# Kernel optimization log

Measured on AMD Instinct MI355X. Metric: run time of the kernel, lower is better.

## Reference

```python
"""Hybrid 4-layer causal decoder trunk (YOCO-style dual path).

Layers 0..N_A-1 (mixer A): chunked causal gMLP spatial gating (12 groups x 128 ch)
  in parallel with 4-head cross-attention into 256 memory tokens, then a gated
  ConvFFN (causal depthwise conv width 3 between up-projection and activation).
After the last A layer (incl. its ConvFFN) one shared MLA key/value side is built
  from the residual stream: compressed latent c_kv (KV_RANK) + one decoupled
  rotary key k_rope (ROPE_DIM).
Layers N_A..DEPTH-1 (mixer B): multi-head latent attention (12 heads, own query
  low-rank path and own per-head up-projections applied in absorbed form) over the
  shared c_kv/k_rope, in parallel with memory cross-attention, then ConvFFN.
Final RMSNorm.

Inputs: x (BATCH, SEQ, D_MODEL) f32, mem (BATCH, 256, D_MODEL) f32,
        positions (BATCH, SEQ) int32, plus parameters.
Output: (BATCH, SEQ, D_MODEL).
"""
import jax, jax.numpy as jnp
from jax import lax

D_MODEL = 2048
BATCH = 8
SEQ = 4096
DEPTH = 4

N_A = DEPTH // 2
N_B = DEPTH - N_A
MIX_W = D_MODEL
MEM_HEADS = 4
MEM_HEAD_DIM = 128
MEM_W = MEM_HEADS * MEM_HEAD_DIM
CHUNK = 128
G_HEADS = 12
G_DIM = 128
G_W = G_HEADS * G_DIM
MLA_HEADS = 12
NOPE_DIM = 128
ROPE_DIM = 64
V_DIM = 128
Q_RANK = 512
KV_RANK = 512
Q_BLOCK = 128
ROPE_THETA = 10000.0
D_FF = 5632
CONV_W = 3
EPS = 1e-6


def rmsnorm(x, g):
    x32 = x.astype(jnp.float32)
    y = x32 * lax.rsqrt(jnp.mean(x32 * x32, axis=-1, keepdims=True) + EPS)
    return (y * g.astype(jnp.float32)).astype(x.dtype)


def rope_tables(positions, dtype):
    inv = 1.0 / (ROPE_THETA ** (jnp.arange(0, ROPE_DIM, 2, dtype=jnp.float32) / ROPE_DIM))
    ang = positions.astype(jnp.float32)[..., None] * inv
    return jnp.cos(ang).astype(dtype), jnp.sin(ang).astype(dtype)


def apply_rope(x, cos, sin):
    x1, x2 = jnp.split(x, 2, axis=-1)
    return jnp.concatenate([x1 * cos - x2 * sin, x2 * cos + x1 * sin], axis=-1)


def spatial_gating(z_u, z_v, g_v, w_sp, b_sp):
    """gMLP SGU: u * (W_s norm(v) + b), W_s causal within 128-position chunks."""
    B, S, _ = z_u.shape
    u = jax.nn.gelu(z_u, approximate=False)
    v = rmsnorm(jax.nn.gelu(z_v, approximate=False), g_v)
    vb = v.reshape(B, S // CHUNK, CHUNK, G_HEADS, G_DIM)
    w = w_sp * jnp.tril(jnp.ones((CHUNK, CHUNK), w_sp.dtype))
    sv = jnp.einsum('gts,bnsgc->bntgc', w, vb) + b_sp.T[None, None, :, :, None]
    return u * sv.reshape(B, S, G_W)


def mla_attention(q_lat, g_q_lat, w_uq, w_uk, w_uv, c_kv, k_rope, cos, sin):
    """Causal MLA over shared latent c_kv (B,S,KV_RANK) and rotary key k_rope (B,S,ROPE_DIM)."""
    B, S, _ = q_lat.shape
    q = (rmsnorm(q_lat, g_q_lat) @ w_uq).reshape(B, S, MLA_HEADS, NOPE_DIM + ROPE_DIM)
    q_nope = q[..., :NOPE_DIM]
    q_rope = apply_rope(q[..., NOPE_DIM:], cos[:, :, None, :], sin[:, :, None, :])
    n_blk = S // Q_BLOCK
    scale = (NOPE_DIM + ROPE_DIM) ** -0.5
    k_pos = jnp.arange(S)

    def to_blocks(t):
        return jnp.moveaxis(t.reshape(B, n_blk, Q_BLOCK, *t.shape[2:]), 1, 0)

    def block(args):
        qn, qr, i = args
        qa = jnp.einsum('bqhn,rhn->bqhr', qn, w_uk)
        s = (jnp.einsum('bqhr,bkr->bhqk', qa, c_kv)
             + jnp.einsum('bqhp,bkp->bhqk', qr, k_rope)).astype(jnp.float32) * scale
        q_pos = i * Q_BLOCK + jnp.arange(Q_BLOCK)
        s = jnp.where(k_pos[None, :] <= q_pos[:, None], s, -jnp.inf)
        p = jax.nn.softmax(s, axis=-1).astype(c_kv.dtype)
        o_lat = jnp.einsum('bhqk,bkr->bqhr', p, c_kv)
        return jnp.einsum('bqhr,rhv->bqhv', o_lat, w_uv)

    o = lax.map(block, (to_blocks(q_nope), to_blocks(q_rope), jnp.arange(n_blk)))
    return jnp.moveaxis(o, 0, 1).reshape(B, S, MLA_HEADS * V_DIM)


def memory_attention(q_m, mem, g_mem, w_mem_kv):
    """4-head cross-attention from every position into the memory tokens."""
    B, S, _ = q_m.shape
    M = mem.shape[1]
    q = q_m.reshape(B, S, MEM_HEADS, MEM_HEAD_DIM)
    kv = rmsnorm(mem, g_mem) @ w_mem_kv
    k = kv[..., :MEM_W].reshape(B, M, MEM_HEADS, MEM_HEAD_DIM)
    v = kv[..., MEM_W:].reshape(B, M, MEM_HEADS, MEM_HEAD_DIM)
    s = jnp.einsum('bshd,bmhd->bhsm', q, k).astype(jnp.float32) * (MEM_HEAD_DIM ** -0.5)
    p = jax.nn.softmax(s, axis=-1).astype(v.dtype)
    return jnp.einsum('bhsm,bmhd->bshd', p, v).reshape(B, S, MEM_W)


def conv_ffn(h, w_up, cw, cb, w_down):
    """Gated MLP with causal depthwise conv (width 3) between up-projection and SiLU gate."""
    S = h.shape[1]
    a = h @ w_up
    ap = jnp.pad(a, ((0, 0), (CONV_W - 1, 0), (0, 0)))
    c = sum(ap[:, k:k + S] * cw[k] for k in range(CONV_W)) + cb
    gate, val = c[..., :D_FF], c[..., D_FF:]
    return (jax.nn.silu(gate) * val) @ w_down


def setup_inputs(seed: int = 0) -> dict:
    key = jax.random.key(seed)
    ks = jax.random.split(key, 26)

    def nrm(k, shape, scale):
        return jax.random.normal(k, shape, jnp.float32) * scale

    def gain(k, shape):
        return 1.0 + 0.05 * jax.random.normal(k, shape, jnp.float32)

    D = D_MODEL
    return {
        "x": nrm(ks[0], (BATCH, SEQ, D), 1.0),
        "mem": nrm(ks[1], (BATCH, 256, D), 1.0),
        "positions": (jnp.arange(SEQ, dtype=jnp.int32)[None, :]
                      + jax.random.randint(ks[2], (BATCH, 1), 0, 1024, dtype=jnp.int32)),
        "g_mix": gain(ks[3], (DEPTH, D)),
        "g_ffn": gain(ks[4], (DEPTH, D)),
        "g_final": gain(ks[5], (D,)),
        "w_in_a": nrm(ks[6], (N_A, D, 2 * G_W + MEM_W), D ** -0.5),
        "g_v": gain(ks[7], (N_A, G_W)),
        "w_sp": nrm(ks[8], (N_A, G_HEADS, CHUNK, CHUNK), CHUNK ** -0.5),
        "b_sp": 1.0 + 0.1 * jax.random.normal(ks[9], (N_A, G_HEADS, CHUNK), jnp.float32),
        "g_kv": gain(ks[10], (D,)),
        "w_kv_a": nrm(ks[11], (D, KV_RANK + ROPE_DIM), D ** -0.5),
        "g_kv_lat": gain(ks[12], (KV_RANK,)),
        "w_in_b": nrm(ks[13], (N_B, D, Q_RANK + MEM_W), D ** -0.5),
        "g_q_lat": gain(ks[14], (N_B, Q_RANK)),
        "w_uq": nrm(ks[15], (N_B, Q_RANK, MLA_HEADS * (NOPE_DIM + ROPE_DIM)), Q_RANK ** -0.5),
        "w_uk": nrm(ks[16], (N_B, KV_RANK, MLA_HEADS, NOPE_DIM), KV_RANK ** -0.5),
        "w_uv": nrm(ks[17], (N_B, KV_RANK, MLA_HEADS, V_DIM), KV_RANK ** -0.5),
        "g_mem": gain(ks[18], (DEPTH, D)),
        "w_mem_kv": nrm(ks[19], (DEPTH, D, 2 * MEM_W), D ** -0.5),
        "w_out": nrm(ks[20], (DEPTH, MIX_W, D), MIX_W ** -0.5),
        "w_ffn_up": nrm(ks[21], (DEPTH, D, 2 * D_FF), D ** -0.5),
        "conv_w": nrm(ks[22], (DEPTH, CONV_W, 2 * D_FF), CONV_W ** -0.5),
        "conv_b": nrm(ks[23], (DEPTH, 2 * D_FF), 0.01),
        "w_ffn_down": nrm(ks[24], (DEPTH, D_FF, D), D_FF ** -0.5),
    }


def reference(x, mem, positions, g_mix, g_ffn, g_final, w_in_a, g_v, w_sp, b_sp,
              g_kv, w_kv_a, g_kv_lat, w_in_b, g_q_lat, w_uq, w_uk, w_uv,
              g_mem, w_mem_kv, w_out, w_ffn_up, conv_w, conv_b, w_ffn_down):
    cos, sin = rope_tables(positions, x.dtype)
    c_kv = None
    k_rope = None
    for l in range(DEPTH):
        if l == N_A:
            kv = rmsnorm(x, g_kv) @ w_kv_a
            c_kv = rmsnorm(kv[..., :KV_RANK], g_kv_lat)
            k_rope = apply_rope(kv[..., KV_RANK:], cos, sin)
        h = rmsnorm(x, g_mix[l])
        if l < N_A:
            z = h @ w_in_a[l]
            main = spatial_gating(z[..., :G_W], z[..., G_W:2 * G_W], g_v[l], w_sp[l], b_sp[l])
            q_m = z[..., 2 * G_W:]
        else:
            j = l - N_A
            z = h @ w_in_b[j]
            main = mla_attention(z[..., :Q_RANK], g_q_lat[j], w_uq[j], w_uk[j], w_uv[j],
                                 c_kv, k_rope, cos, sin)
            q_m = z[..., Q_RANK:]
        mo = memory_attention(q_m, mem, g_mem[l], w_mem_kv[l])
        x = x + jnp.concatenate([main, mo], axis=-1) @ w_out[l]
        x = x + conv_ffn(rmsnorm(x, g_ffn[l]), w_ffn_up[l], conv_w[l], conv_b[l], w_ffn_down[l])
    return rmsnorm(x, g_final)
```

## Files before the change

kernel.hip:

```cpp
#include <hip/hip_runtime.h>
#include <hip/hip_cooperative_groups.h>
#include <cstdio>
#include <cstring>
namespace cg = cooperative_groups;

#define LAS __attribute__((address_space(3)))
typedef unsigned short bf16_t;
typedef short bf16x8 __attribute__((ext_vector_type(8)));
typedef short s16x4 __attribute__((ext_vector_type(4)));
typedef float f32x4 __attribute__((ext_vector_type(4)));
typedef float f32x2 __attribute__((ext_vector_type(2)));
typedef float f32x16 __attribute__((ext_vector_type(16)));
typedef unsigned u32x4 __attribute__((ext_vector_type(4)));
typedef unsigned u32x2 __attribute__((ext_vector_type(2)));

constexpr int DM = 2048, NB = 8, SEQ = 4096, MTOK = NB * SEQ, NMEM = 256, MMEM = NB * NMEM;
constexpr int GW = 1536, ZA_W = 3584, ZB_W = 1024, QW = 2304, KVW = 768, DFF = 5632, DFF2 = 11264;
constexpr float EPS = 1e-6f;
constexpr float LOG2E = 1.4426950408889634f;
constexpr float SC_MEM = 0.08838834764831845f * LOG2E;
constexpr float SC_MLA = 0.07216878364870323f * LOG2E;

constexpr size_t MiB = 1u << 20;
constexpr size_t WS_RS = 1 * MiB;
constexpr size_t WS_CS = 2 * MiB;
constexpr size_t WS_MEMB = 10 * MiB;
constexpr size_t WS_MEMK = 18 * MiB;
constexpr size_t WS_MEMVT = 26 * MiB;
constexpr size_t WS_W = 34 * MiB;
constexpr size_t WS_XB = 396 * MiB;
constexpr size_t WS_KVB = 524 * MiB;
constexpr size_t WS_KN = 572 * MiB;
constexpr size_t WS_VT = 668 * MiB;
constexpr size_t WS_HALO = 764 * MiB;
constexpr size_t WS_R = 852 * MiB;
constexpr size_t WS_CAT = WS_R + 224 * MiB;
constexpr size_t WS_Q = WS_R + 64 * MiB;
constexpr size_t WS_END = 1204 * MiB;

typedef __bf16 bf16x2_t __attribute__((ext_vector_type(2)));
__device__ __forceinline__ unsigned cvt_pk_bf16(float lo, float hi) { const f32x2 v = {lo, hi}; const bf16x2_t b = __builtin_convertvector(v, bf16x2_t); return __builtin_bit_cast(unsigned, b); }
__device__ __forceinline__ float wave_sum(float v) {
#pragma unroll
  for (int o = 1; o < 64; o <<= 1) v += __shfl_xor(v, o);
  return v;
}
__device__ __forceinline__ f32x2 gelu_pk(f32x2 v) {
  const f32x2 av = __builtin_elementwise_abs(v), d = av * 0.2316418882f + 1.0f;
  f32x2 t; t.x = __builtin_amdgcn_rcpf(d.x); t.y = __builtin_amdgcn_rcpf(d.y);
  f32x2 q = t * 0.5307027145f + (-0.7265760135f); q = q * t + 0.7107068705f; q = q * t + (-0.142248368f); q = q * t + 0.127414796f; q = q * t;
  const f32x2 s = (v * v) * (-0.72134752044f);
  f32x2 e; e.x = __builtin_amdgcn_exp2f(s.x); e.y = __builtin_amdgcn_exp2f(s.y);
  const f32x2 m = v * (q * e), r = v - m;
  f32x2 o; o.x = v.x < 0.f ? m.x : r.x; o.y = v.y < 0.f ? m.y : r.y; return o;
}
__device__ __forceinline__ f32x4 gelu4(f32x4 v) { f32x2 a = gelu_pk((f32x2){v[0], v[1]}), b = gelu_pk((f32x2){v[2], v[3]}); return (f32x4){a.x, a.y, b.x, b.y}; }
__device__ __forceinline__ float silu1(float x) { return x * __builtin_amdgcn_rcpf(1.0f + __builtin_amdgcn_exp2f(-x * LOG2E)); }
__device__ __forceinline__ float ror1(float v) { return __builtin_bit_cast(float, __builtin_amdgcn_update_dpp(0, __builtin_bit_cast(int, v), 0x121, 0xf, 0xf, true)); }
__device__ __forceinline__ float ror2(float v) { return __builtin_bit_cast(float, __builtin_amdgcn_update_dpp(0, __builtin_bit_cast(int, v), 0x122, 0xf, 0xf, true)); }
__device__ __forceinline__ float shr1o(float old, float v) { return __builtin_bit_cast(float, __builtin_amdgcn_update_dpp(__builtin_bit_cast(int, old), __builtin_bit_cast(int, v), 0x111, 0xf, 0xf, false)); }
__device__ __forceinline__ float shr2o(float old, float v) { return __builtin_bit_cast(float, __builtin_amdgcn_update_dpp(__builtin_bit_cast(int, old), __builtin_bit_cast(int, v), 0x112, 0xf, 0xf, false)); }
__device__ __forceinline__ f32x4 shr1ov(f32x4 o, f32x4 v) { return (f32x4){shr1o(o[0], v[0]), shr1o(o[1], v[1]), shr1o(o[2], v[2]), shr1o(o[3], v[3])}; }
__device__ __forceinline__ f32x4 shr2ov(f32x4 o, f32x4 v) { return (f32x4){shr2o(o[0], v[0]), shr2o(o[1], v[1]), shr2o(o[2], v[2]), shr2o(o[3], v[3])}; }
__device__ __forceinline__ f32x4 ror1v(f32x4 v) { return (f32x4){ror1(v[0]), ror1(v[1]), ror1(v[2]), ror1(v[3])}; }
// ... 132 lines not shown
    if constexpr (ALIGN_EPI) { if (wr == 1) PG8_BAR; }
  }
  PG8_WAIT_V(0);
  if constexpr (!ALIGN_EPI) { if (wr == 0) PG8_BAR; }
  PG8_BAR;
#undef PG8_SA
#undef PG8_SB
#undef PG8_STAGE
#undef PG8_LDA
#undef PG8_LDB
#undef PG8_MMA
#undef PG8_WAIT_V
#undef PG8_WAIT_L
#undef PG8_BAR
#undef PG8_SCHED
}
}
using pg8::Unit; using pg8::HALF;
typedef f32x4 Acc[2][2][4][2];

struct EpiG {
  static constexpr bool PERM = true, INIT = false;
  bf16_t* O; int ldc;
  const float* rss; float rinvD;
  const float* css; float cinvD;
  int gelu_hi;
  int ss_lo, ss_hi; float* ssacc;
  int rope_mode;
  const f32x2* cs;
  int sc_lo; float sc_val;
  __device__ __forceinline__ void operator()(Acc& acc, const Unit& u, int wr, int wc, int fr, int fq) const {
    const int ct = u.pn * 256;
    const bool do_gelu = ct < gelu_hi, do_ss = (ct >= ss_lo && ct < ss_hi), do_sc = ct >= sc_lo;
    float rsv[2][4];
#pragma unroll
    for (int ai = 0; ai < 2; ++ai)
#pragma unroll
      for (int m = 0; m < 4; ++m) rsv[ai][m] = rss ? rss[u.pm * 256 + ai * HALF + wr * 64 + m * 16 + fr] : 1.0f;
    f32x4 cq[2][2];
#pragma unroll
    for (int bj = 0; bj < 2; ++bj) { const int c0 = ct + bj * HALF + wc * 32 + 8 * fq;
      cq[bj][0] = css ? *(const f32x4*)(css + c0) : (f32x4){1.f, 1.f, 1.f, 1.f}; cq[bj][1] = css ? *(const f32x4*)(css + c0 + 4) : (f32x4){1.f, 1.f, 1.f, 1.f}; }
    if (rss) {
#pragma unroll
      for (int ai = 0; ai < 2; ++ai)
#pragma unroll
        for (int m = 0; m < 4; ++m) rsv[ai][m] = __builtin_amdgcn_rsqf(rsv[ai][m] * rinvD + EPS);
    }
    if (css) {
#pragma unroll
      for (int bj = 0; bj < 2; ++bj)
#pragma unroll
        for (int h = 0; h < 2; ++h)
#pragma unroll
          for (int j = 0; j < 4; ++j) cq[bj][h][j] = __builtin_amdgcn_rsqf(cq[bj][h][j] * cinvD + EPS);
    }
#pragma unroll
    for (int ai = 0; ai < 2; ++ai)
#pragma unroll
      for (int m = 0; m < 4; ++m) {
        const int row = u.pm * 256 + ai * HALF + wr * 64 + m * 16 + fr;
        const float rs = rsv[ai][m];
        float ss = 0.f;
#pragma unroll
        for (int bj = 0; bj < 2; ++bj) {
          const int c0 = ct + bj * HALF + wc * 32 + 8 * fq;
          f32x4 v0 = acc[ai][bj][m][0] * rs, v1 = acc[ai][bj][m][1] * rs;
          if (css) { v0 = v0 * cq[bj][0]; v1 = v1 * cq[bj][1]; }
          if (do_gelu) { v0 = gelu4(v0); v1 = gelu4(v1); }
          if (do_ss) ss += (v0[0] * v0[0] + v0[1] * v0[1]) + (v0[2] * v0[2] + v0[3] * v0[3]) + (v1[0] * v1[0] + v1[1] * v1[1]) + (v1[2] * v1[2] + v1[3] * v1[3]);
          int roff = -1;
          if (rope_mode == 1) { const int d = c0 % 192; if (d >= 128) roff = d - 128; }
          else if (rope_mode == 2) { if (c0 >= 512 && c0 < 576) roff = c0 - 512; }
          if (roff >= 0) {
            const f32x2* t = cs + (size_t)row * 32 + (roff >> 1);
            const f32x2 t0 = t[0], t1 = t[1], t2 = t[2], t3 = t[3];
            f32x4 w0, w1;
            w0[0] = v0[0] * t0.x - v0[1] * t0.y; w0[1] = v0[1] * t0.x + v0[0] * t0.y;
            w0[2] = v0[2] * t1.x - v0[3] * t1.y; w0[3] = v0[3] * t1.x + v0[2] * t1.y;
            w1[0] = v1[0] * t2.x - v1[1] * t2.y; w1[1] = v1[1] * t2.x + v1[0] * t2.y;
            w1[2] = v1[2] * t3.x - v1[3] * t3.y; w1[3] = v1[3] * t3.x + v1[2] * t3.y;
            v0 = w0; v1 = w1;
          }
          if (do_sc) { v0 = v0 * sc_val; v1 = v1 * sc_val; }
          u32x4 w; w.x = cvt_pk_bf16(v0[0], v0[1]); w.y = cvt_pk_bf16(v0[2], v0[3]); w.z = cvt_pk_bf16(v1[0], v1[1]); w.w = cvt_pk_bf16(v1[2], v1[3]);
          *(u32x4*)(O + (size_t)row * ldc + c0) = w;
        }
        if (do_ss) { ss += __shfl_xor(ss, 16); ss += __shfl_xor(ss, 32); if (fq == 0) atomicAdd(ssacc + row, ss); }
      }
  }
};

struct EpiRes {
  static constexpr bool PERM = false, INIT = true;
  const float* xold; float* xnew; bf16_t* xb; float* ssacc;
  __device__ __forceinline__ void init(Acc& acc, const Unit& u, int wr, int wc, int fr, int fq) const {
    const int col0 = u.pn * 256 + wc * 32 + 4 * fq;
#pragma unroll
    for (int ai = 0; ai < 2; ++ai)
#pragma unroll
      for (int bj = 0; bj < 2; ++bj)
#pragma unroll
        for (int m = 0; m < 4; ++m)
#pragma unroll
          for (int n = 0; n < 2; ++n) {
            const int row = u.pm * 256 + ai * HALF + wr * 64 + m * 16 + fr;
            acc[ai][bj][m][n] = *(const f32x4*)(xold + (size_t)row * DM + col0 + bj * HALF + n * 16);
          }
  }
  __device__ __forceinline__ void operator()(Acc& acc, const Unit& u, int wr, int wc, int fr, int fq) const {
    const int col0 = u.pn * 256 + wc * 32 + 4 * fq;
#pragma unroll
    for (int ai = 0; ai < 2; ++ai)
#pragma unroll
      for (int m = 0; m < 4; ++m) {
        const int row = u.pm * 256 + ai * HALF + wr * 64 + m * 16 + fr;
        float ss = 0.f;
#pragma unroll
        for (int bj = 0; bj < 2; ++bj)
#pragma unroll
          for (int n = 0; n < 2; ++n) {
            const size_t off = (size_t)row * DM + col0 + bj * HALF + n * 16;
            const f32x4 v = acc[ai][bj][m][n];
            *(f32x4*)(xnew + off) = v;
            u32x2 w; w.x = cvt_pk_bf16(v[0], v[1]); w.y = cvt_pk_bf16(v[2], v[3]);
            *(u32x2*)(xb + off) = w;
            ss += (v[0] * v[0] + v[1] * v[1]) + (v[2] * v[2] + v[3] * v[3]);
          }
        ss += __shfl_xor(ss, 16); ss += __shfl_xor(ss, 32);
        if (fq == 0) atomicAdd(ssacc + row, ss);
      }
  }
};

struct EpiUp {
  static constexpr bool PERM = true, INIT = false;
  bf16_t* g; float* halo; const float* rss; const float* cw; const float* cb; LAS unsigned char* epl;
  __device__ __forceinline__ void operator()(Acc& acc, const Unit& u, int wr, int wc, int fr, int fq) const {
    const int rowb = u.pm * 256 + wr * 64;
    const int c0 = u.pn * 128 + wc * 32 + 8 * fq;
    float rr[2][4];
#pragma unroll
    for (int ai = 0; ai < 2; ++ai)
#pragma unroll
      for (int m = 0; m < 4; ++m) rr[ai][m] = rss[rowb + ai * HALF + m * 16 + fr];
    LAS unsigned char* wl = epl + (wr * 4 + wc) * 1024;
    { const int lane = fq * 16 + fr, arr = lane >> 3, part = lane & 7, col = u.pn * 128 + wc * 32 + 4 * part;
      const float* sp = ((arr & 3) == 3 ? cb : cw + (size_t)(arr & 3) * DFF2) + (arr >> 2) * DFF + col;
      const f32x4 wv = *(const f32x4*)sp;
      *(LAS f32x4*)(wl + lane * 16) = wv; }
#pragma unroll
    for (int ai = 0; ai < 2; ++ai)
#pragma unroll
      for (int m = 0; m < 4; ++m) {
        const float r = __builtin_amdgcn_rsqf(rr[ai][m] * (1.0f / DM) + EPS);
#pragma unroll
        for (int bj = 0; bj < 2; ++bj)
#pragma unroll
          for (int n = 0; n < 2; ++n) acc[ai][bj][m][n] = acc[ai][bj][m][n] * r;
      }
    asm volatile("s_waitcnt lgkmcnt(0)" ::: "memory");
#pragma unroll
    for (int n = 0; n < 2; ++n) {
      const int cc = c0 + 4 * n;
      const LAS unsigned char* wp = wl + (8 * fq + 4 * n) * 4;
      const f32x4 wg0 = *(const LAS f32x4*)(wp), wg1 = *(const LAS f32x4*)(wp + 128), wg2 = *(const LAS f32x4*)(wp + 256), bg = *(const LAS f32x4*)(wp + 384);
      const f32x4 wv0 = *(const LAS f32x4*)(wp + 512), wv1 = *(const LAS f32x4*)(wp + 640), wv2 = *(const LAS f32x4*)(wp + 768), bv = *(const LAS f32x4*)(wp + 896);
#pragma unroll
// ... 195 lines not shown
  }
  __syncthreads();
}

constexpr int NWD = 27;
struct WDesc { const float* src; const float* scale; bf16_t* dst; int K, Ns, Nd, kind, item0, pad; };
struct Args { const float* in[25]; float* out; unsigned char* ws; WDesc wd[NWD]; int nitems; int pad; };

__device__ __forceinline__ int srccol(int kind, int n) {
  if (kind == 0) return n;
  if (kind == 1) { if (n < 512) return n; if (n < 576) { const int r = n - 512; return 512 + ((r & 1) ? 32 : 0) + (r >> 1); } return -1; }
  if (kind == 2) { const int h = n / 192, d = n - h * 192; if (d < 128) return n; const int r = d - 128; return h * 192 + 128 + ((r & 1) ? 32 : 0) + (r >> 1); }
  { const int t = n >> 8, w = n & 255; return (w >> 7) * DFF + 128 * t + (w & 127); }
}

constexpr int LDS_BYTES = 140 * 1024;
#ifndef ONLY
#define ONLY 0
#endif
#define EN(k) (ONLY == 0 || ONLY == (k))
typedef __attribute__((address_space(4))) const Args CArgs;
#define DERIVE_PTRS(ap) \
  unsigned char* ws = (ap)->ws; \
  float* rsA = (float*)(ws + WS_RS); float* rsB = rsA + MTOK; float* rsV = rsB + MTOK; float* rsQ = rsV + MTOK; float* rsKV = rsQ + MTOK; float* rsM = rsKV + MTOK; \
  f32x2* cs = (f32x2*)(ws + WS_CS); \
  bf16_t* memb = (bf16_t*)(ws + WS_MEMB); bf16_t* memk = (bf16_t*)(ws + WS_MEMK); bf16_t* memvt = (bf16_t*)(ws + WS_MEMVT); \
  bf16_t* xb = (bf16_t*)(ws + WS_XB); bf16_t* kvb = (bf16_t*)(ws + WS_KVB); bf16_t* kn = (bf16_t*)(ws + WS_KN); bf16_t* vT = (bf16_t*)(ws + WS_VT); \
  float* halo = (float*)(ws + WS_HALO); \
  bf16_t* gbuf = (bf16_t*)(ws + WS_R); bf16_t* zbuf = (bf16_t*)(ws + WS_R); bf16_t* cat = (bf16_t*)(ws + WS_CAT); bf16_t* qbuf = (bf16_t*)(ws + WS_Q); \
  const float* x_in = (ap)->in[0]; float* xo = (ap)->out; \
  (void)rsA; (void)rsB; (void)rsV; (void)rsQ; (void)rsKV; (void)rsM; (void)cs; (void)memb; (void)memk; (void)memvt; (void)xb; (void)kvb; (void)kn; (void)vT; (void)halo; (void)gbuf; (void)zbuf; (void)cat; (void)qbuf; (void)x_in; (void)xo;
__global__ void __launch_bounds__(512, 2) yoco_fwd(Args a) {
  extern __shared__ __attribute__((aligned(16))) unsigned char lds_raw[];
  LAS unsigned char* lds = (LAS unsigned char*)lds_raw;
  cg::grid_group grid = cg::this_grid();
  volatile LAS unsigned* xst = (volatile LAS unsigned*)(lds + 131072 + 64);
  if (threadIdx.x < 4) xst[threadIdx.x] = 0u;
  __syncthreads();
#define DERIVE_IDS \
  int tid_o = threadIdx.x; asm volatile("" : "+v"(tid_o)); \
  const int tid = tid_o, lane = tid & 63, wave = __builtin_amdgcn_readfirstlane(tid >> 6); \
  const int G = gridDim.x, bx = blockIdx.x; \
  const int vcu = (G % 8 == 0) ? (bx % 8) * (G / 8) + bx / 8 : bx; \
  const int gw = vcu * 8 + wave, NGW = G * 8; \
  const size_t gtid = (size_t)bx * 512 + tid, NGT = (size_t)G * 512; \
  (void)lane; (void)wave; (void)vcu; (void)gw; (void)NGW; (void)gtid; (void)NGT;
  {
// ... 14 lines not shown
        for (int i = 0; i < 32; ++i) wv[i] = sp[(size_t)(2 * i) * Ns]; }
      if (scale) {
#pragma unroll
        for (int i = 0; i < 32; ++i) wv[i] *= scale[k0 + 2 * i + (lane >> 5)];
      }
#pragma unroll
      for (int i = 0; i < 32; ++i) scr[(2 * i + (lane >> 5)) * 33 + (lane & 31)] = (sc >= 0) ? wv[i] : 0.f;
      asm volatile("s_waitcnt lgkmcnt(0)" ::: "memory");
      const int c = lane & 7;
#pragma unroll
      for (int j = 0; j < 4; ++j) { const int n = (lane >> 3) + 8 * j; const LAS float* s = scr + (8 * c) * 33 + n;
        u32x4 o; o.x = cvt_pk_bf16(s[0 * 33], s[1 * 33]); o.y = cvt_pk_bf16(s[2 * 33], s[3 * 33]); o.z = cvt_pk_bf16(s[4 * 33], s[5 * 33]); o.w = cvt_pk_bf16(s[6 * 33], s[7 * 33]);
        *(u32x4*)(dst + (size_t)(n0 + n) * K + k0 + 8 * c) = o; }
      asm volatile("s_waitcnt lgkmcnt(0)" ::: "memory");
    }
    for (int r = gw; r < MTOK + MMEM; r += NGW) {
      const bool ism = r >= MTOK; const int rr = ism ? r - MTOK : r;
      const f32x4* xr = (const f32x4*)((ism ? a.in[1] : x_in) + (size_t)rr * DM) + lane;
      u32x2* o8 = (u32x2*)((ism ? memb : xb) + (size_t)rr * DM) + lane;
      float s = 0.f;
#pragma unroll
      for (int j = 0; j < 8; ++j) { const f32x4 v = xr[64 * j]; s += (v[0] * v[0] + v[1] * v[1]) + (v[2] * v[2] + v[3] * v[3]); u32x2 w; w.x = cvt_pk_bf16(v[0], v[1]); w.y = cvt_pk_bf16(v[2], v[3]); o8[64 * j] = w; }
      s = wave_sum(s);
      if (lane == 0) (ism ? rsM : rsA)[rr] = s;
    }
    const int* pos = (const int*)a.in[2];
    for (size_t i = gtid; i < (size_t)MTOK * 32; i += NGT) {
      const int row = (int)(i >> 5), j = (int)(i & 31);
      const float inv = 1.0f / powf(10000.0f, (float)(2 * j) / 64.0f);
      const float ang = (float)pos[row] * inv;
      const double rev = (double)ang * 0.15915494309189535;
      const float fr = (float)(rev - floor(rev));
      cs[i] = (f32x2){__builtin_amdgcn_cosf(fr), __builtin_amdgcn_sinf(fr)};
    }
    for (size_t i = gtid; i < (size_t)MTOK * 4; i += NGT) rsB[i] = 0.f;
    if (bx == 0) for (int i = tid; i < XCD_BAR_WORDS; i += 512) ((unsigned*)ws)[i] = 0u;
  }
  grid.sync();
  const XcdBarrier xbar = xcd_barrier_post((unsigned*)a.ws, xst);

  pg8::StaticOrder S;
#pragma unroll 1
  for (int l = -1; l < 4; ++l) {
    const bool isA = l < 2; const int j = l - 2;
#pragma unroll 1
    for (int s = 0; s < 10; ++s) {
      CArgs* ap = (CArgs*)__builtin_amdgcn_kernarg_segment_ptr(); asm volatile("" : "+s"(ap));
      DERIVE_PTRS(ap)
      DERIVE_IDS
      int type = 0; bool sync = false;
      pg8::Gemm g{nullptr, nullptr, 0, 0, 0, 0, 0}; int corder = bx;
      EpiG eg{nullptr, 0, nullptr, 0.f, nullptr, 0.f, 0, 0, 0, nullptr, 0, nullptr, 1 << 30, 1.f};
      EpiRes er{nullptr, nullptr, xb, nullptr};
      if (l < 0) {
        if (s < 8) {
          const int ml = s >> 1; const bf16_t* wt = ap->wd[9 + ml].dst;
          type = 1; corder = (bx + 16 * s) % G; sync = (s == 7);
          if (!(s & 1)) { g = pg8::Gemm{memb, wt, MMEM, 512, DM, DM, DM}; eg.O = memk + (size_t)ml * MMEM * 512; eg.ldc = 512; eg.rss = rsM; eg.rinvD = 1.0f / DM; }
          else { g = pg8::Gemm{wt + (size_t)512 * DM, memb, 512, MMEM, DM, DM, DM}; eg.O = memvt + (size_t)ml * 512 * MMEM; eg.ldc = MMEM; eg.css = rsM; eg.cinvD = 1.0f / DM; }
        }
      } else {
        switch (s) {
          case 0: if (l == 2) { type = 1; sync = true;
              g = pg8::Gemm{xb, ap->wd[4].dst, MTOK, KVW, DM, DM, DM};
              eg.O = kvb; eg.ldc = KVW; eg.rss = rsA; eg.rinvD = 1.0f / DM; eg.ss_lo = 0; eg.ss_hi = 512; eg.ssacc = rsKV; eg.rope_mode = 2; eg.cs = cs; } break;
          case 1: type = 1; eg.O = zbuf; eg.rss = rsA; eg.rinvD = 1.0f / DM; eg.sc_val = SC_MEM;
            if (isA) { sync = true; g = pg8::Gemm{xb, ap->wd[l].dst, MTOK, ZA_W, DM, DM, DM}; eg.ldc = ZA_W; eg.gelu_hi = 2 * GW; eg.ss_lo = GW; eg.ss_hi = 2 * GW; eg.ssacc = rsV; eg.sc_lo = 2 * GW; }
            else { g = pg8::Gemm{xb, ap->wd[2 + j].dst, MTOK, ZB_W, DM, DM, DM}; eg.ldc = ZB_W; eg.ss_lo = 0; eg.ss_hi = 512; eg.ssacc = rsQ; eg.sc_lo = 512; }
            break;
          case 2: if (!isA) { type = 1; g = pg8::Gemm{kvb, ap->wd[5 + j].dst, MTOK, GW, 512, KVW, 512}; eg.O = kn; eg.ldc = GW; eg.rss = rsKV; eg.rinvD = 1.0f / 512; } break;
          case 3: if (!isA) { type = 1; sync = true; g = pg8::Gemm{ap->wd[7 + j].dst, kvb, GW, MTOK, 512, 512, KVW}; eg.O = vT; eg.ldc = MTOK; eg.css = rsKV; eg.cinvD = 1.0f / 512; } break;
          case 4: if (!isA) { type = 1; sync = true; g = pg8::Gemm{zbuf, ap->wd[13 + j].dst, MTOK, QW, 512, ZB_W, 512};
              eg.O = qbuf; eg.ldc = QW; eg.rss = rsQ; eg.rinvD = 1.0f / 512; eg.rope_mode = 1; eg.cs = cs; eg.sc_lo = 0; eg.sc_val = SC_MLA; } break;
          case 5: type = 4; sync = true; break;
          case 6: type = 2; sync = true; g = pg8::Gemm{cat, ap->wd[15 + l].dst, MTOK, DM, DM, DM, DM}; er.xold = (l == 0) ? x_in : xo; er.xnew = xo; er.ssacc = rsB; break;
          case 7: type = 3; sync = true; g = pg8::Gemm{xb, ap->wd[19 + l].dst, MTOK, DFF2, DM, DM, DM}; break;
          case 8: type = 5; sync = true; break;
          case 9: type = 2; sync = true; g = pg8::Gemm{gbuf, ap->wd[23 + l].dst, MTOK, DM, DFF, DFF, DFF}; er.xold = xo; er.xnew = xo; er.ssacc = rsA; break;
        }
      }
      if (type == 1 && EN(1)) { S.init(g.M, g.N, G, corder); pg8::gemm_phase<EpiG>(lds, g, S, eg); }
      else if (type == 2 && EN(2)) {
        S.init(g.M, g.N, G, corder); pg8::gemm_phase<EpiRes>(lds, g, S, er);
        if (s == 6) for (size_t i = gtid; i < (size_t)MTOK; i += NGT) { rsA[i] = 0.f; rsV[i] = 0.f; rsQ[i] = 0.f; }
      }
      else if (type == 3 && EN(3)) {
        S.init(g.M, g.N, G, corder);
        EpiUp E{gbuf, halo, rsB, ap->in[22] + (size_t)l * 3 * DFF2, ap->in[23] + (size_t)l * DFF2, lds + 131072 + 1024};
        pg8::gemm_phase<EpiUp>(lds, g, S, E);
      }
      else if (type == 4 && (EN(4) || EN(6) || EN(7))) {
        if (isA && EN(4)) {
          const float* wsp = ap->in[8] + (size_t)l * 12 * 128 * 128; const float* bsp = ap->in[9] + (size_t)l * 12 * 128; const float* gv = ap->in[7] + (size_t)l * GW;
          LAS unsigned char* Wl = lds; LAS unsigned char* Vt = lds + 128 * 272;
          const int r32 = lane & 31, hi = lane >> 5, tb = wave & 3, chh = wave >> 2;
          f32x4 wreg[8], qreg = (f32x4){0.f, 0.f, 0.f, 0.f}; u32x4 vreg[4];
#pragma unroll
          for (int i = 0; i < 8; ++i) wreg[i] = (f32x4){0.f, 0.f, 0.f, 0.f};
#pragma unroll
          for (int i = 0; i < 4; ++i) vreg[i] = (u32x4){0u, 0u, 0u, 0u};
          if (vcu < NB * 32 * 12) { const int gi_ = (vcu) % 12, tok0_ = ((vcu) / 12) * 128;
#pragma unroll
              for (int i = 0; i < 8; ++i) { const int idx = tid + i * 512, t = idx >> 5, s4 = (idx & 31) * 4; wreg[i] = *(const f32x4*)(wsp + ((size_t)gi_ * 128 + t) * 128 + s4); }
              qreg = *(const f32x4*)(rsV + tok0_ + (tid & 31) * 4);
#pragma unroll
              for (int i = 0; i < 4; ++i) { const int idx = tid + i * 512, sr = (idx >> 8) * 16 + (idx & 15), c8 = ((idx >> 4) & 15) * 8;
                vreg[i] = *(const u32x4*)(zbuf + (size_t)(tok0_ + sr) * ZA_W + GW + gi_ * 128 + c8); } }
          for (int uidx = vcu; uidx < NB * 32 * 12; uidx += G) {
            const int gi = uidx % 12, bn = uidx / 12, tok0 = bn * 128;
            { f32x4 rq;
#pragma unroll
              for (int e = 0; e < 4; ++e) rq[e] = __builtin_amdgcn_rsqf(qreg[e] * (1.0f / GW) + EPS);
#pragma unroll
              for (int i = 0; i < 8; ++i) { const int idx = tid + i * 512, t = idx >> 5, s4 = (idx & 31) * 4;
                f32x4 w = wreg[i];
#pragma unroll
                for (int e = 0; e < 4; ++e) w[e] = (s4 + e <= t) ? w[e] * rq[e] : 0.f;
                *(LAS u32x2*)(Wl + t * 272 + s4 * 2) = (u32x2){cvt_pk_bf16(w[0], w[1]), cvt_pk_bf16(w[2], w[3])}; } }
#pragma unroll
            for (int i = 0; i < 4; ++i) { const int idx = tid + i * 512, sr = (idx >> 8) * 16 + (idx & 15), c8 = ((idx >> 4) & 15) * 8;
              const unsigned vv[4] = {vreg[i].x, vreg[i].y, vreg[i].z, vreg[i].w};
#pragma unroll
              for (int e = 0; e < 4; ++e) { *(LAS unsigned short*)(Vt + (c8 + 2 * e) * 272 + sr * 2) = (unsigned short)(vv[e] & 0xffffu); *(LAS unsigned short*)(Vt + (c8 + 2 * e + 1) * 272 + sr * 2) = (unsigned short)(vv[e] >> 16); } }
            __syncthreads();
            if (uidx + G < NB * 32 * 12) { const int gi_ = (uidx + G) % 12, tok0_ = ((uidx + G) / 12) * 128;
#pragma unroll
              for (int i = 0; i < 8; ++i) { const int idx = tid + i * 512, t = idx >> 5, s4 = (idx & 31) * 4; wreg[i] = *(const f32x4*)(wsp + ((size_t)gi_ * 128 + t) * 128 + s4); }
              qreg = *(const f32x4*)(rsV + tok0_ + (tid & 31) * 4);
#pragma unroll
              for (int i = 0; i < 4; ++i) { const int idx = tid + i * 512, sr = (idx >> 8) * 16 + (idx & 15), c8 = ((idx >> 4) & 15) * 8;
                vreg[i] = *(const u32x4*)(zbuf + (size_t)(tok0_ + sr) * ZA_W + GW + gi_ * 128 + c8); } }
            f32x16 acc2[2];
#pragma unroll
            for (int cb = 0; cb < 2; ++cb)
#pragma unroll
              for (int i = 0; i < 16; ++i) acc2[cb][i] = 0.f;
            const int nks = 2 * (tb + 1);
            for (int ks = 0; ks < nks; ++ks) {
              const bf16x8 wf = *(const LAS bf16x8*)(Wl + (32 * tb + r32) * 272 + ks * 32 + hi * 16);
#pragma unroll
              for (int cb = 0; cb < 2; ++cb) {
                const bf16x8 vf = *(const LAS bf16x8*)(Vt + (64 * chh + 32 * cb + r32) * 272 + ks * 32 + hi * 16);
                acc2[cb] = __builtin_amdgcn_mfma_f32_32x32x16_bf16(vf, wf, acc2[cb], 0, 0, 0);
              }
            }
            const int t = 32 * tb + r32; const float bt = bsp[gi * 128 + t];
            const size_t rowoff = (size_t)(tok0 + t);
#pragma unroll
            for (int cb = 0; cb < 2; ++cb)
#pragma unroll
              for (int ig = 0; ig < 4; ++ig) {
// ... 5 lines not shown
                *(u32x2*)(cat + rowoff * DM + c) = (u32x2){cvt_pk_bf16(o0, o1), cvt_pk_bf16(o2, o3)};
              }
            __syncthreads();
          }
        } else if (!isA && EN(6)) {
          for (int p = 6 * vcu; p < 1536; p += 6 * G)
#pragma unroll 1
            for (int uu = p; uu < p + 6 && uu < 1536; ++uu) {
              const int pp = uu >> 1, half = uu & 1, bh = pp >> 3, i8 = pp & 7, b = bh / 12, h = bh - b * 12;
              const int qblk = half ? i8 : 15 - i8; const size_t row0 = (size_t)b * SEQ + qblk * 256;
              attn_unit<192, true>(lds, qbuf + row0 * QW + h * 192, QW, kn + (size_t)b * SEQ * GW + h * 128, GW, kvb + (size_t)b * SEQ * KVW + 512, KVW,
                                   vT + (size_t)(h * 128) * MTOK + (size_t)b * SEQ, MTOK, (qblk + 1) * 4, qblk * 256, cat + row0 * DM + h * 128, DM);
            }
        }
        if (EN(7)) {
          const bf16_t* qm = zbuf + (isA ? 2 * GW : 512); const int ldq = isA ? ZA_W : ZB_W;
#pragma unroll 1
          for (int uidx = vcu; uidx < NB * 4 * 16; uidx += G) {
            const int qblk = uidx & 15, bh = uidx >> 4, b = bh >> 2, h = bh & 3; const size_t row0 = (size_t)b * SEQ + qblk * 256;
            attn_unit<128, false>(lds, qm + row0 * ldq + h * 128, ldq, memk + (size_t)l * MMEM * 512 + (size_t)b * NMEM * 512 + h * 128, 512, nullptr, 0,
                                  memvt + (size_t)l * 512 * MMEM + (size_t)(h * 128) * MMEM + b * NMEM, MMEM, 4, 0, cat + row0 * DM + GW + h * 128, DM);
          }
        }
        for (size_t i = gtid; i < (size_t)MTOK; i += NGT) rsB[i] = 0.f;
      }
      else if (type == 5 && EN(5)) {
        const float* cw = ap->in[22] + (size_t)l * 3 * DFF2; const float* cb = ap->in[23] + (size_t)l * DFF2;
        for (size_t idx = gtid; idx < (size_t)1024 * (DFF / 4); idx += NGT) {
          const int rowi = (int)(idx / (DFF / 4)), c4 = (int)(idx % (DFF / 4)) * 4, blk = rowi >> 1, rr = rowi & 1;
          const bool hp = (blk & 63) != 0;
          const float* H0 = halo + (size_t)blk * 4 * DFF2; const float* Hp = H0 - (size_t)4 * DFF2;
          f32x4 cv[2];
#pragma unroll
          for (int part = 0; part < 2; ++part) {
            const int off = part * DFF + c4; const f32x4 z4 = (f32x4){0.f, 0.f, 0.f, 0.f};
            const f32x4 a0 = *(const f32x4*)(H0 + (size_t)rr * DFF2 + off);
            const f32x4 p3 = hp ? *(const f32x4*)(Hp + (size_t)3 * DFF2 + off) : z4;
            const f32x4 a1 = rr ? *(const f32x4*)(H0 + off) : p3;
            const f32x4 a2 = rr ? p3 : (hp ? *(const f32x4*)(Hp + (size_t)2 * DFF2 + off) : z4);
            cv[part] = *(const f32x4*)(cw + 2 * DFF2 + off) * a0 + *(const f32x4*)(cw + DFF2 + off) * a1 + *(const f32x4*)(cw + off) * a2 + *(const f32x4*)(cb + off);
          }
          u32x2 w; w.x = cvt_pk_bf16(silu1(cv[0][0]) * cv[1][0], silu1(cv[0][1]) * cv[1][1]); w.y = cvt_pk_bf16(silu1(cv[0][2]) * cv[1][2], silu1(cv[0][3]) * cv[1][3]);
          *(u32x2*)(gbuf + (size_t)(blk * 64 + rr) * DFF + c4) = w;
        }
      }
      if (sync) xcd_barrier(xbar);
    }
  }
  {
    const Args* ap = &a; DERIVE_PTRS(ap)
    DERIVE_IDS
    const float* gf = a.in[5];
    for (size_t i = gtid; i < (size_t)MTOK * (DM / 4); i += NGT) {
      const int row = (int)(i / (DM / 4)), c4 = (int)(i % (DM / 4)) * 4;
      const float r = __builtin_amdgcn_rsqf(rsA[row] * (1.0f / DM) + EPS);
      f32x4* p = (f32x4*)(xo + (size_t)row * DM + c4);
      *p = *p * r * *(const f32x4*)(gf + c4);
    }
  }
}

extern "C" void kernel_launch(void* const* d_in, const int* in_sizes, int n_in, void* d_out, int out_size, void* d_ws, size_t ws_size, hipStream_t stream) {
  static int grid_blocks = 0;
  if (!grid_blocks) {
    int dev = 0, cus = 0, per_cu = 0;
    (void)hipGetDevice(&dev);
    (void)hipDeviceGetAttribute(&cus, hipDeviceAttributeMultiprocessorCount, dev);
    (void)hipFuncSetAttribute((const void*)yoco_fwd, hipFuncAttributeMaxDynamicSharedMemorySize, LDS_BYTES);
    (void)hipOccupancyMaxActiveBlocksPerMultiprocessor(&per_cu, (const void*)yoco_fwd, 512, LDS_BYTES);
    if (per_cu < 1) per_cu = 1;
    grid_blocks = cus * per_cu;
    if (ws_size < WS_END) fprintf(stderr, "kernel_launch: workspace too small: %zu < %zu\n", ws_size, (size_t)WS_END);
  }
  Args a; memset(&a, 0, sizeof(a));
  for (int i = 0; i < 25; ++i) a.in[i] = (const float*)d_in[i];
  a.out = (float*)d_out; a.ws = (unsigned char*)d_ws;
  const float* const* in = a.in;
  bf16_t* wp = (bf16_t*)((unsigned char*)d_ws + WS_W);
  int nd = 0, items = 0;
  auto add = [&](const float* src, const float* scale, int K, int Ns, int Nd, int kind) {
// ... 19 lines not shown
```

Measured before the change: 13.30 ms.

## Keep residual stream in bf16 only and use fixed-point sum-of-squares atomics

Drops the f32 copy of the residual stream. The residual GEMM epilogue now initializes from and writes back only the bf16 buffer, and the final RMSNorm reads bf16 as well, which removes large f32 read/write traffic each layer. Row sum-of-squares accumulators switch from float atomics to 64-bit fixed-point integer atomics, making the accumulation deterministic. The risk is precision loss from accumulating residuals in bf16 across layers, and fixed-point overflow or truncation for large sums of squares.

```diff
diff --git a/kernel.hip b/kernel.hip
--- a/kernel.hip
+++ b/kernel.hip
@@ -22,7 +22,7 @@
 constexpr float SC_MLA = 0.07216878364870323f * LOG2E;
 
 constexpr size_t MiB = 1u << 20;
-constexpr size_t WS_RS = 1 * MiB;
+constexpr size_t WS_RS = 1204 * MiB;
 constexpr size_t WS_CS = 2 * MiB;
 constexpr size_t WS_MEMB = 10 * MiB;
 constexpr size_t WS_MEMK = 18 * MiB;
@@ -36,10 +36,15 @@
 constexpr size_t WS_R = 852 * MiB;
 constexpr size_t WS_CAT = WS_R + 224 * MiB;
 constexpr size_t WS_Q = WS_R + 64 * MiB;
-constexpr size_t WS_END = 1204 * MiB;
+constexpr size_t WS_END = 1206 * MiB;
 
 typedef __bf16 bf16x2_t __attribute__((ext_vector_type(2)));
 __device__ __forceinline__ unsigned cvt_pk_bf16(float lo, float hi) { const f32x2 v = {lo, hi}; const bf16x2_t b = __builtin_convertvector(v, bf16x2_t); return __builtin_bit_cast(unsigned, b); }
+typedef long long i64;
+constexpr float FX_SCALE = 16777216.0f, FX_INV = 1.0f / 16777216.0f;
+__device__ __forceinline__ i64 f2fx(float s) { return (i64)(s * FX_SCALE); }
+__device__ __forceinline__ float fx2f(i64 v) { return (float)v * FX_INV; }
+__device__ __forceinline__ void fx_add(i64* p, float s) { atomicAdd((unsigned long long*)p, (unsigned long long)f2fx(s)); }
 __device__ __forceinline__ float wave_sum(float v) {
 #pragma unroll
   for (int o = 1; o < 64; o <<= 1) v += __shfl_xor(v, o);
@@ -218,10 +223,10 @@
 struct EpiG {
   static constexpr bool PERM = true, INIT = false;
   bf16_t* O; int ldc;
-  const float* rss; float rinvD;
-  const float* css; float cinvD;
+  const i64* rss; float rinvD;
+  const i64* css; float cinvD;
   int gelu_hi;
-  int ss_lo, ss_hi; float* ssacc;
+  int ss_lo, ss_hi; i64* ssacc;
   int rope_mode;
   const f32x2* cs;
   int sc_lo; float sc_val;
@@ -232,11 +237,14 @@
 #pragma unroll
     for (int ai = 0; ai < 2; ++ai)
 #pragma unroll
-      for (int m = 0; m < 4; ++m) rsv[ai][m] = rss ? rss[u.pm * 256 + ai * HALF + wr * 64 + m * 16 + fr] : 1.0f;
+      for (int m = 0; m < 4; ++m) rsv[ai][m] = rss ? fx2f(rss[u.pm * 256 + ai * HALF + wr * 64 + m * 16 + fr]) : 1.0f;
     f32x4 cq[2][2];
 #pragma unroll
     for (int bj = 0; bj < 2; ++bj) { const int c0 = ct + bj * HALF + wc * 32 + 8 * fq;
-      cq[bj][0] = css ? *(const f32x4*)(css + c0) : (f32x4){1.f, 1.f, 1.f, 1.f}; cq[bj][1] = css ? *(const f32x4*)(css + c0 + 4) : (f32x4){1.f, 1.f, 1.f, 1.f}; }
+      cq[bj][0] = (f32x4){1.f, 1.f, 1.f, 1.f}; cq[bj][1] = cq[bj][0];
+      if (css) {
+#pragma unroll
+        for (int j = 0; j < 4; ++j) { cq[bj][0][j] = fx2f(css[c0 + j]); cq[bj][1][j] = fx2f(css[c0 + 4 + j]); } } }
     if (rss) {
 #pragma unroll
       for (int ai = 0; ai < 2; ++ai)
@@ -282,30 +290,28 @@
           u32x4 w; w.x = cvt_pk_bf16(v0[0], v0[1]); w.y = cvt_pk_bf16(v0[2], v0[3]); w.z = cvt_pk_bf16(v1[0], v1[1]); w.w = cvt_pk_bf16(v1[2], v1[3]);
           *(u32x4*)(O + (size_t)row * ldc + c0) = w;
         }
-        if (do_ss) { ss += __shfl_xor(ss, 16); ss += __shfl_xor(ss, 32); if (fq == 0) atomicAdd(ssacc + row, ss); }
+        if (do_ss) { ss += __shfl_xor(ss, 16); ss += __shfl_xor(ss, 32); if (fq == 0) fx_add(ssacc + row, ss); }
       }
   }
 };
 
 struct EpiRes {
-  static constexpr bool PERM = false, INIT = true;
-  const float* xold; float* xnew; bf16_t* xb; float* ssacc;
+  static constexpr bool PERM = true, INIT = true;
+  bf16_t* xb; i64* ssacc;
   __device__ __forceinline__ void init(Acc& acc, const Unit& u, int wr, int wc, int fr, int fq) const {
-    const int col0 = u.pn * 256 + wc * 32 + 4 * fq;
 #pragma unroll
     for (int ai = 0; ai < 2; ++ai)
 #pragma unroll
       for (int bj = 0; bj < 2; ++bj)
 #pragma unroll
-        for (int m = 0; m < 4; ++m)
-#pragma unroll
-          for (int n = 0; n < 2; ++n) {
-            const int row = u.pm * 256 + ai * HALF + wr * 64 + m * 16 + fr;
-            acc[ai][bj][m][n] = *(const f32x4*)(xold + (size_t)row * DM + col0 + bj * HALF + n * 16);
-          }
+        for (int m = 0; m < 4; ++m) {
+          const int row = u.pm * 256 + ai * HALF + wr * 64 + m * 16 + fr, c0 = u.pn * 256 + bj * HALF + wc * 32 + 8 * fq;
+          const u32x4 w = *(const u32x4*)(xb + (size_t)row * DM + c0);
+          acc[ai][bj][m][0] = (f32x4){__uint_as_float(w.x << 16), __uint_as_float(w.x & 0xffff0000u), __uint_as_float(w.y << 16), __uint_as_float(w.y & 0xffff0000u)};
+          acc[ai][bj][m][1] = (f32x4){__uint_as_float(w.z << 16), __uint_as_float(w.z & 0xffff0000u), __uint_as_float(w.w << 16), __uint_as_float(w.w & 0xffff0000u)};
+        }
   }
   __device__ __forceinline__ void operator()(Acc& acc, const Unit& u, int wr, int wc, int fr, int fq) const {
-    const int col0 = u.pn * 256 + wc * 32 + 4 * fq;
 #pragma unroll
     for (int ai = 0; ai < 2; ++ai)
 #pragma unroll
@@ -313,25 +319,22 @@
         const int row = u.pm * 256 + ai * HALF + wr * 64 + m * 16 + fr;
         float ss = 0.f;
 #pragma unroll
-        for (int bj = 0; bj < 2; ++bj)
-#pragma unroll
-          for (int n = 0; n < 2; ++n) {
-            const size_t off = (size_t)row * DM + col0 + bj * HALF + n * 16;
-            const f32x4 v = acc[ai][bj][m][n];
-            *(f32x4*)(xnew + off) = v;
-            u32x2 w; w.x = cvt_pk_bf16(v[0], v[1]); w.y = cvt_pk_bf16(v[2], v[3]);
-            *(u32x2*)(xb + off) = w;
-            ss += (v[0] * v[0] + v[1] * v[1]) + (v[2] * v[2] + v[3] * v[3]);
-          }
+        for (int bj = 0; bj < 2; ++bj) {
+          const int c0 = u.pn * 256 + bj * HALF + wc * 32 + 8 * fq;
+          const f32x4 v0 = acc[ai][bj][m][0], v1 = acc[ai][bj][m][1];
+          u32x4 w; w.x = cvt_pk_bf16(v0[0], v0[1]); w.y = cvt_pk_bf16(v0[2], v0[3]); w.z = cvt_pk_bf16(v1[0], v1[1]); w.w = cvt_pk_bf16(v1[2], v1[3]);
+          *(u32x4*)(xb + (size_t)row * DM + c0) = w;
+          ss += (v0[0] * v0[0] + v0[1] * v0[1]) + (v0[2] * v0[2] + v0[3] * v0[3]) + (v1[0] * v1[0] + v1[1] * v1[1]) + (v1[2] * v1[2] + v1[3] * v1[3]);
+        }
         ss += __shfl_xor(ss, 16); ss += __shfl_xor(ss, 32);
-        if (fq == 0) atomicAdd(ssacc + row, ss);
+        if (fq == 0) fx_add(ssacc + row, ss);
       }
   }
 };
 
 struct EpiUp {
   static constexpr bool PERM = true, INIT = false;
-  bf16_t* g; float* halo; const float* rss; const float* cw; const float* cb; LAS unsigned char* epl;
+  bf16_t* g; float* halo; const i64* rss; const float* cw; const float* cb; LAS unsigned char* epl;
   __device__ __forceinline__ void operator()(Acc& acc, const Unit& u, int wr, int wc, int fr, int fq) const {
     const int rowb = u.pm * 256 + wr * 64;
     const int c0 = u.pn * 128 + wc * 32 + 8 * fq;
@@ -339,7 +342,7 @@
 #pragma unroll
     for (int ai = 0; ai < 2; ++ai)
 #pragma unroll
-      for (int m = 0; m < 4; ++m) rr[ai][m] = rss[rowb + ai * HALF + m * 16 + fr];
+      for (int m = 0; m < 4; ++m) rr[ai][m] = fx2f(rss[rowb + ai * HALF + m * 16 + fr]);
     LAS unsigned char* wl = epl + (wr * 4 + wc) * 1024;
     { const int lane = fq * 16 + fr, arr = lane >> 3, part = lane & 7, col = u.pn * 128 + wc * 32 + 4 * part;
       const float* sp = ((arr & 3) == 3 ? cb : cw + (size_t)(arr & 3) * DFF2) + (arr >> 2) * DFF + col;
@@ -581,7 +584,7 @@
 typedef __attribute__((address_space(4))) const Args CArgs;
 #define DERIVE_PTRS(ap) \
   unsigned char* ws = (ap)->ws; \
-  float* rsA = (float*)(ws + WS_RS); float* rsB = rsA + MTOK; float* rsV = rsB + MTOK; float* rsQ = rsV + MTOK; float* rsKV = rsQ + MTOK; float* rsM = rsKV + MTOK; \
+  i64* rsA = (i64*)(ws + WS_RS); i64* rsB = rsA + MTOK; i64* rsV = rsB + MTOK; i64* rsQ = rsV + MTOK; i64* rsKV = rsQ + MTOK; i64* rsM = rsKV + MTOK; \
   f32x2* cs = (f32x2*)(ws + WS_CS); \
   bf16_t* memb = (bf16_t*)(ws + WS_MEMB); bf16_t* memk = (bf16_t*)(ws + WS_MEMK); bf16_t* memvt = (bf16_t*)(ws + WS_MEMVT); \
   bf16_t* xb = (bf16_t*)(ws + WS_XB); bf16_t* kvb = (bf16_t*)(ws + WS_KVB); bf16_t* kn = (bf16_t*)(ws + WS_KN); bf16_t* vT = (bf16_t*)(ws + WS_VT); \
@@ -642,7 +645,7 @@
 #pragma unroll
       for (int j = 0; j < 8; ++j) { const f32x4 v = xr[64 * j]; s += (v[0] * v[0] + v[1] * v[1]) + (v[2] * v[2] + v[3] * v[3]); u32x2 w; w.x = cvt_pk_bf16(v[0], v[1]); w.y = cvt_pk_bf16(v[2], v[3]); o8[64 * j] = w; }
       s = wave_sum(s);
-      if (lane == 0) (ism ? rsM : rsA)[rr] = s;
+      if (lane == 0) (ism ? rsM : rsA)[rr] = f2fx(s);
     }
     const int* pos = (const int*)a.in[2];
     for (size_t i = gtid; i < (size_t)MTOK * 32; i += NGT) {
@@ -653,7 +656,7 @@
       const float fr = (float)(rev - floor(rev));
       cs[i] = (f32x2){__builtin_amdgcn_cosf(fr), __builtin_amdgcn_sinf(fr)};
     }
-    for (size_t i = gtid; i < (size_t)MTOK * 4; i += NGT) rsB[i] = 0.f;
+    for (size_t i = gtid; i < (size_t)MTOK * 4; i += NGT) rsB[i] = 0;
     if (bx == 0) for (int i = tid; i < XCD_BAR_WORDS; i += 512) ((unsigned*)ws)[i] = 0u;
   }
   grid.sync();
@@ -671,7 +674,7 @@
       int type = 0; bool sync = false;
       pg8::Gemm g{nullptr, nullptr, 0, 0, 0, 0, 0}; int corder = bx;
       EpiG eg{nullptr, 0, nullptr, 0.f, nullptr, 0.f, 0, 0, 0, nullptr, 0, nullptr, 1 << 30, 1.f};
-      EpiRes er{nullptr, nullptr, xb, nullptr};
+      EpiRes er{xb, nullptr};
       if (l < 0) {
         if (s < 8) {
           const int ml = s >> 1; const bf16_t* wt = ap->wd[9 + ml].dst;
@@ -693,16 +696,16 @@
           case 4: if (!isA) { type = 1; sync = true; g = pg8::Gemm{zbuf, ap->wd[13 + j].dst, MTOK, QW, 512, ZB_W, 512};
               eg.O = qbuf; eg.ldc = QW; eg.rss = rsQ; eg.rinvD = 1.0f / 512; eg.rope_mode = 1; eg.cs = cs; eg.sc_lo = 0; eg.sc_val = SC_MLA; } break;
           case 5: type = 4; sync = true; break;
-          case 6: type = 2; sync = true; g = pg8::Gemm{cat, ap->wd[15 + l].dst, MTOK, DM, DM, DM, DM}; er.xold = (l == 0) ? x_in : xo; er.xnew = xo; er.ssacc = rsB; break;
+          case 6: type = 2; sync = true; g = pg8::Gemm{cat, ap->wd[15 + l].dst, MTOK, DM, DM, DM, DM}; er.ssacc = rsB; break;
           case 7: type = 3; sync = true; g = pg8::Gemm{xb, ap->wd[19 + l].dst, MTOK, DFF2, DM, DM, DM}; break;
           case 8: type = 5; sync = true; break;
-          case 9: type = 2; sync = true; g = pg8::Gemm{gbuf, ap->wd[23 + l].dst, MTOK, DM, DFF, DFF, DFF}; er.xold = xo; er.xnew = xo; er.ssacc = rsA; break;
+          case 9: type = 2; sync = true; g = pg8::Gemm{gbuf, ap->wd[23 + l].dst, MTOK, DM, DFF, DFF, DFF}; er.ssacc = rsA; break;
         }
       }
       if (type == 1 && EN(1)) { S.init(g.M, g.N, G, corder); pg8::gemm_phase<EpiG>(lds, g, S, eg); }
       else if (type == 2 && EN(2)) {
         S.init(g.M, g.N, G, corder); pg8::gemm_phase<EpiRes>(lds, g, S, er);
-        if (s == 6) for (size_t i = gtid; i < (size_t)MTOK; i += NGT) { rsA[i] = 0.f; rsV[i] = 0.f; rsQ[i] = 0.f; }
+        if (s == 6) for (size_t i = gtid; i < (size_t)MTOK; i += NGT) { rsA[i] = 0; rsV[i] = 0; rsQ[i] = 0; }
       }
       else if (type == 3 && EN(3)) {
         S.init(g.M, g.N, G, corder);
@@ -722,7 +725,7 @@
           if (vcu < NB * 32 * 12) { const int gi_ = (vcu) % 12, tok0_ = ((vcu) / 12) * 128;
 #pragma unroll
               for (int i = 0; i < 8; ++i) { const int idx = tid + i * 512, t = idx >> 5, s4 = (idx & 31) * 4; wreg[i] = *(const f32x4*)(wsp + ((size_t)gi_ * 128 + t) * 128 + s4); }
-              qreg = *(const f32x4*)(rsV + tok0_ + (tid & 31) * 4);
+              { const i64* qp = rsV + tok0_ + (tid & 31) * 4; qreg = (f32x4){fx2f(qp[0]), fx2f(qp[1]), fx2f(qp[2]), fx2f(qp[3])}; }
 #pragma unroll
               for (int i = 0; i < 4; ++i) { const int idx = tid + i * 512, sr = (idx >> 8) * 16 + (idx & 15), c8 = ((idx >> 4) & 15) * 8;
                 vreg[i] = *(const u32x4*)(zbuf + (size_t)(tok0_ + sr) * ZA_W + GW + gi_ * 128 + c8); } }
@@ -746,7 +749,7 @@
             if (uidx + G < NB * 32 * 12) { const int gi_ = (uidx + G) % 12, tok0_ = ((uidx + G) / 12) * 128;
 #pragma unroll
               for (int i = 0; i < 8; ++i) { const int idx = tid + i * 512, t = idx >> 5, s4 = (idx & 31) * 4; wreg[i] = *(const f32x4*)(wsp + ((size_t)gi_ * 128 + t) * 128 + s4); }
-              qreg = *(const f32x4*)(rsV + tok0_ + (tid & 31) * 4);
+              { const i64* qp = rsV + tok0_ + (tid & 31) * 4; qreg = (f32x4){fx2f(qp[0]), fx2f(qp[1]), fx2f(qp[2]), fx2f(qp[3])}; }
 #pragma unroll
               for (int i = 0; i < 4; ++i) { const int idx = tid + i * 512, sr = (idx >> 8) * 16 + (idx & 15), c8 = ((idx >> 4) & 15) * 8;
                 vreg[i] = *(const u32x4*)(zbuf + (size_t)(tok0_ + sr) * ZA_W + GW + gi_ * 128 + c8); } }
@@ -798,7 +801,7 @@
                                   memvt + (size_t)l * 512 * MMEM + (size_t)(h * 128) * MMEM + b * NMEM, MMEM, 4, 0, cat + row0 * DM + GW + h * 128, DM);
           }
         }
-        for (size_t i = gtid; i < (size_t)MTOK; i += NGT) rsB[i] = 0.f;
+        for (size_t i = gtid; i < (size_t)MTOK; i += NGT) rsB[i] = 0;
       }
       else if (type == 5 && EN(5)) {
         const float* cw = ap->in[22] + (size_t)l * 3 * DFF2; const float* cb = ap->in[23] + (size_t)l * DFF2;
@@ -827,11 +830,15 @@
     const Args* ap = &a; DERIVE_PTRS(ap)
     DERIVE_IDS
     const float* gf = a.in[5];
-    for (size_t i = gtid; i < (size_t)MTOK * (DM / 4); i += NGT) {
-      const int row = (int)(i / (DM / 4)), c4 = (int)(i % (DM / 4)) * 4;
-      const float r = __builtin_amdgcn_rsqf(rsA[row] * (1.0f / DM) + EPS);
-      f32x4* p = (f32x4*)(xo + (size_t)row * DM + c4);
-      *p = *p * r * *(const f32x4*)(gf + c4);
+    for (size_t i = gtid; i < (size_t)MTOK * (DM / 8); i += NGT) {
+      const int row = (int)(i / (DM / 8)), c8 = (int)(i % (DM / 8)) * 8;
+      const float r = __builtin_amdgcn_rsqf(fx2f(rsA[row]) * (1.0f / DM) + EPS);
+      const u32x4 w = *(const u32x4*)(xb + (size_t)row * DM + c8);
+      const f32x4 g0 = *(const f32x4*)(gf + c8), g1 = *(const f32x4*)(gf + c8 + 4);
+      f32x4 o0 = (f32x4){__uint_as_float(w.x << 16), __uint_as_float(w.x & 0xffff0000u), __uint_as_float(w.y << 16), __uint_as_float(w.y & 0xffff0000u)};
+      f32x4 o1 = (f32x4){__uint_as_float(w.z << 16), __uint_as_float(w.z & 0xffff0000u), __uint_as_float(w.w << 16), __uint_as_float(w.w & 0xffff0000u)};
+      *(f32x4*)(xo + (size_t)row * DM + c8) = o0 * r * g0;
+      *(f32x4*)(xo + (size_t)row * DM + c8 + 4) = o1 * r * g1;
     }
   }
 }
```

Result: faster. 12.66 ms (-4.8%).
